# Performance work log

Hardware: AMD Instinct MI355X
Metric: run time of the kernel (lower is better)

The kernel has to match this reference:

```python
"""Hybrid decoder residual block: parallel Mamba-2 SSD mixer and differential attention, merged by per-channel sigmoid gates (Griffin-style), followed by a SwiGLU FFN. Sandwich RMSNorm around both sub-layers.

Inputs:
  x          (BATCH, SEQ, D_MODEL) float32 residual stream
  positions  (BATCH, SEQ) int32 absolute token positions (used by partial rotary)
  per-layer parameters stacked on a leading DEPTH axis
Output:
  (BATCH, SEQ, D_MODEL) float32
"""
import math
import jax, jax.numpy as jnp
from jax import lax

D_MODEL = 1024
BATCH = 8
SEQ = 2048
DEPTH = 1

SSM_EXPAND = 2
SSM_D_INNER = SSM_EXPAND * D_MODEL
SSM_HEAD_DIM = 64
SSM_N_HEADS = SSM_D_INNER // SSM_HEAD_DIM
SSM_N_GROUPS = 4
SSM_HEADS_PER_GROUP = SSM_N_HEADS // SSM_N_GROUPS
SSM_D_STATE = 128
SSM_CONV = 4
SSM_CHUNK = 128
SSM_CONV_DIM = SSM_D_INNER + 2 * SSM_N_GROUPS * SSM_D_STATE

ATT_HEAD_DIM = 64
ATT_N_HEADS = D_MODEL // (2 * ATT_HEAD_DIM)
ATT_V_DIM = 2 * ATT_HEAD_DIM
ATT_Q_BLOCK = 128
ROPE_THETA = 500000.0
ROPE_DIM = ATT_HEAD_DIM // 4

FFN_HIDDEN = ((8 * D_MODEL + 3 * 256 - 1) // (3 * 256)) * 256

RMS_EPS = 1e-6

Z_END = SSM_D_INNER
XBC_END = Z_END + SSM_CONV_DIM
DT_END = XBC_END + SSM_N_HEADS
Q_END = DT_END + 2 * ATT_N_HEADS * ATT_HEAD_DIM
K_END = Q_END + 2 * ATT_N_HEADS * ATT_HEAD_DIM
V_END = K_END + ATT_N_HEADS * ATT_V_DIM
IN_COLS = V_END + 2 * D_MODEL


def rmsnorm(x, w):
    xf = x.astype(jnp.float32)
    y = xf * lax.rsqrt(jnp.mean(xf * xf, axis=-1, keepdims=True) + RMS_EPS)
    return (y * w.astype(jnp.float32)).astype(x.dtype)


def rope_partial(x, positions):
    half = ROPE_DIM // 2
    inv_freq = ROPE_THETA ** (-jnp.arange(0, ROPE_DIM, 2, dtype=jnp.float32) / ROPE_DIM)
    ang = positions.astype(jnp.float32)[..., None] * inv_freq
    cos = jnp.cos(ang)[:, :, None, :]
    sin = jnp.sin(ang)[:, :, None, :]
    x1 = x[..., :half].astype(jnp.float32)
    x2 = x[..., half:ROPE_DIM].astype(jnp.float32)
    rot = jnp.concatenate([x1 * cos - x2 * sin, x2 * cos + x1 * sin], axis=-1)
    return jnp.concatenate([rot.astype(x.dtype), x[..., ROPE_DIM:]], axis=-1)


def causal_depthwise_conv(u, w, b):
    out = lax.conv_general_dilated(
        u, w[:, None, :].astype(u.dtype), window_strides=(1,), padding=[(SSM_CONV - 1, 0)],
        dimension_numbers=("NWC", "WIO", "NWC"), feature_group_count=u.shape[-1])
    return out + b


def ssd_chunked(xh, dt, A, Bm, Cm):
    b, S = xh.shape[0], xh.shape[1]
    nc = S // SSM_CHUNK
    G, R, P, N = SSM_N_GROUPS, SSM_HEADS_PER_GROUP, SSM_HEAD_DIM, SSM_D_STATE
    xdt = (xh * dt[..., None]).reshape(b, nc, SSM_CHUNK, G, R, P)
    dA = (dt * A).reshape(b, nc, SSM_CHUNK, G, R)
    Bc = Bm.reshape(b, nc, SSM_CHUNK, G, N)
    Cc = Cm.reshape(b, nc, SSM_CHUNK, G, N)
    a_cs = jnp.cumsum(dA, axis=2)
    causal = jnp.tril(jnp.ones((SSM_CHUNK, SSM_CHUNK), dtype=bool))
    seg = a_cs[:, :, :, None] - a_cs[:, :, None, :]
    decay = jnp.exp(jnp.where(causal[None, None, :, :, None, None], seg, -jnp.inf))
    cb = jnp.einsum("bclgn,bcsgn->bclsg", Cc, Bc)
    y_diag = jnp.einsum("bclsg,bclsgr,bcsgrp->bclgrp", cb, decay, xdt)
    decay_to_end = jnp.exp(a_cs[:, :, -1:] - a_cs)
    chunk_states = jnp.einsum("bclgn,bclgr,bclgrp->bcgrpn", Bc, decay_to_end, xdt)
    chunk_decay = jnp.exp(a_cs[:, :, -1])

    def step(h, inp):
        st, dec = inp
        return h * dec[..., None, None] + st, h

    h0 = jnp.zeros((b, G, R, P, N), dtype=chunk_states.dtype)
    _, h_in = lax.scan(step, h0, (jnp.moveaxis(chunk_states, 1, 0), jnp.moveaxis(chunk_decay, 1, 0)))
    h_in = jnp.moveaxis(h_in, 0, 1)
    y_off = jnp.einsum("bclgn,bcgrpn,bclgr->bclgrp", Cc, h_in, jnp.exp(a_cs))
    return (y_diag + y_off).reshape(b, S, SSM_N_HEADS, P)


def mamba2_mixer(z, xbc, dt_raw, conv_w, conv_b, dt_bias, a_log, d_skip, norm_w):
    b, S, _ = z.shape
    xbc = jax.nn.silu(causal_depthwise_conv(xbc, conv_w, conv_b))
    xs, Bm, Cm = jnp.split(xbc, [SSM_D_INNER, SSM_D_INNER + SSM_N_GROUPS * SSM_D_STATE], axis=-1)
    xh = xs.reshape(b, S, SSM_N_HEADS, SSM_HEAD_DIM)
    Bm = Bm.reshape(b, S, SSM_N_GROUPS, SSM_D_STATE)
    Cm = Cm.reshape(b, S, SSM_N_GROUPS, SSM_D_STATE)
    dt = jax.nn.softplus((dt_raw + dt_bias).astype(jnp.float32))
    A = -jnp.exp(a_log.astype(jnp.float32))
    y = ssd_chunked(xh, dt, A, Bm, Cm) + xh * d_skip[:, None]
    y = y.reshape(b, S, SSM_D_INNER) * jax.nn.silu(z)
    g = y.reshape(b, S, SSM_N_GROUPS, SSM_D_INNER // SSM_N_GROUPS).astype(jnp.float32)
    g = g * lax.rsqrt(jnp.mean(g * g, axis=-1, keepdims=True) + RMS_EPS)
    return (g.reshape(b, S, SSM_D_INNER) * norm_w.astype(jnp.float32)).astype(z.dtype)


def diff_attention(q, k, v, positions, lam_q1, lam_k1, lam_q2, lam_k2, subln_w, lam_init):
    b, S, _ = q.shape
    H, d = ATT_N_HEADS, ATT_HEAD_DIM
    q = rope_partial(q.reshape(b, S, 2 * H, d), positions).reshape(b, S, H, 2, d)
    k = rope_partial(k.reshape(b, S, 2 * H, d), positions).reshape(b, S, H, 2, d)
    v = v.reshape(b, S, H, ATT_V_DIM)
    lam = (jnp.exp(jnp.sum(lam_q1.astype(jnp.float32) * lam_k1.astype(jnp.float32)))
           - jnp.exp(jnp.sum(lam_q2.astype(jnp.float32) * lam_k2.astype(jnp.float32))) + lam_init)
    nb = S // ATT_Q_BLOCK
    qb = (q * (d ** -0.5)).reshape(b, nb, ATT_Q_BLOCK, H, 2, d).transpose(1, 0, 2, 3, 4, 5)
    key_pos = jnp.arange(S)

    def block(args):
        qi, i = args
        s = jnp.einsum("bqhmd,bkhmd->bhmqk", qi, k).astype(jnp.float32)
        q_pos = i * ATT_Q_BLOCK + jnp.arange(ATT_Q_BLOCK)
        mask = key_pos[None, :] <= q_pos[:, None]
        p = jax.nn.softmax(jnp.where(mask, s, -jnp.inf), axis=-1)
        w = p[:, :, 0] - lam * p[:, :, 1]
        return jnp.einsum("bhqk,bkhe->bqhe", w.astype(v.dtype), v)

    o = lax.map(block, (qb, jnp.arange(nb)))
    o = o.transpose(1, 0, 2, 3, 4).reshape(b, S, H, ATT_V_DIM)
    o = rmsnorm(o, subln_w) * (1.0 - lam_init)
    return o.reshape(b, S, H * ATT_V_DIM)


def setup_inputs(seed: int = 0) -> dict:
    key = jax.random.key(seed)
    ks = jax.random.split(key, 24)
    f32 = jnp.float32

    def nrm(k, shape, scale):
        return jax.random.normal(k, shape, f32) * scale

    def gain(k, n):
        return 1.0 + 0.02 * jax.random.normal(k, (DEPTH, n), f32)

    x = jax.random.normal(ks[0], (BATCH, SEQ, D_MODEL), f32)
    offsets = jax.random.randint(ks[1], (BATCH, 1), 0, 4096, dtype=jnp.int32)
    positions = jnp.arange(SEQ, dtype=jnp.int32)[None, :] + offsets
    u = jax.random.uniform(ks[5], (DEPTH, SSM_N_HEADS), f32)
    dt0 = jnp.exp(u * (math.log(0.1) - math.log(0.001)) + math.log(0.001))
    dt_bias = dt0 + jnp.log(-jnp.expm1(-dt0))
    a_log = jnp.log(jax.random.uniform(ks[6], (DEPTH, SSM_N_HEADS), f32, 1.0, 16.0))
    return {
        "x": x,
        "positions": positions,
        "w_in": nrm(ks[2], (DEPTH, D_MODEL, IN_COLS), D_MODEL ** -0.5),
        "conv_w": nrm(ks[3], (DEPTH, SSM_CONV, SSM_CONV_DIM), SSM_CONV ** -0.5),
        "conv_b": nrm(ks[4], (DEPTH, SSM_CONV_DIM), 0.02),
        "dt_bias": dt_bias,
        "a_log": a_log,
        "d_skip": 1.0 + 0.02 * jax.random.normal(ks[7], (DEPTH, SSM_N_HEADS), f32),
        "ssm_norm_w": gain(ks[8], SSM_D_INNER),
        "w_ssm_out": nrm(ks[9], (DEPTH, SSM_D_INNER, D_MODEL), SSM_D_INNER ** -0.5),
        "lam_q1": nrm(ks[10], (DEPTH, ATT_HEAD_DIM), 0.1),
        "lam_k1": nrm(ks[11], (DEPTH, ATT_HEAD_DIM), 0.1),
        "lam_q2": nrm(ks[12], (DEPTH, ATT_HEAD_DIM), 0.1),
        "lam_k2": nrm(ks[13], (DEPTH, ATT_HEAD_DIM), 0.1),
        "attn_subln_w": gain(ks[14], ATT_V_DIM),
        "w_attn_out": nrm(ks[15], (DEPTH, ATT_N_HEADS * ATT_V_DIM, D_MODEL), (ATT_N_HEADS * ATT_V_DIM) ** -0.5),
        "w_mix_out": nrm(ks[16], (DEPTH, D_MODEL, D_MODEL), D_MODEL ** -0.5),
        "norm_pre_mix": gain(ks[17], D_MODEL),
        "norm_post_mix": gain(ks[18], D_MODEL),
        "norm_pre_ffn": gain(ks[19], D_MODEL),
        "norm_post_ffn": gain(ks[20], D_MODEL),
        "w_ffn_gate": nrm(ks[21], (DEPTH, D_MODEL, FFN_HIDDEN), D_MODEL ** -0.5),
        "w_ffn_up": nrm(ks[22], (DEPTH, D_MODEL, FFN_HIDDEN), D_MODEL ** -0.5),
        "w_ffn_down": nrm(ks[23], (DEPTH, FFN_HIDDEN, D_MODEL), FFN_HIDDEN ** -0.5),
    }


def reference(x, positions, w_in, conv_w, conv_b, dt_bias, a_log, d_skip, ssm_norm_w, w_ssm_out,
              lam_q1, lam_k1, lam_q2, lam_k2, attn_subln_w, w_attn_out, w_mix_out,
              norm_pre_mix, norm_post_mix, norm_pre_ffn, norm_post_ffn,
              w_ffn_gate, w_ffn_up, w_ffn_down):
    for l in range(DEPTH):
        lam_init = 0.8 - 0.6 * math.exp(-0.3 * l)
        h = rmsnorm(x, norm_pre_mix[l])
        proj = h @ w_in[l]
        z, xbc, dt_raw, q, k, v, gate_logits = jnp.split(
            proj, [Z_END, XBC_END, DT_END, Q_END, K_END, V_END], axis=-1)
        y_ssm = mamba2_mixer(z, xbc, dt_raw, conv_w[l], conv_b[l], dt_bias[l], a_log[l],
                             d_skip[l], ssm_norm_w[l]) @ w_ssm_out[l]
        y_att = diff_attention(q, k, v, positions, lam_q1[l], lam_k1[l], lam_q2[l], lam_k2[l],
                               attn_subln_w[l], lam_init) @ w_attn_out[l]
        gates = jax.nn.sigmoid(gate_logits.astype(jnp.float32)).astype(x.dtype)
        g_ssm, g_att = jnp.split(gates, 2, axis=-1)
        mixed = (g_ssm * y_ssm + g_att * y_att) @ w_mix_out[l]
        x = x + rmsnorm(mixed, norm_post_mix[l])
        h = rmsnorm(x, norm_pre_ffn[l])
        f = (jax.nn.silu(h @ w_ffn_gate[l]) * (h @ w_ffn_up[l])) @ w_ffn_down[l]
        x = x + rmsnorm(f, norm_post_ffn[l])
    return x
```

## Files before the change

### kernel.hip

```cpp
#include <hip/hip_runtime.h>
#include <hip/hip_cooperative_groups.h>
#include <cstdio>
#include <cstdint>
namespace cg = cooperative_groups;

#define LAS __attribute__((address_space(3)))
typedef unsigned short bf16_t;
typedef short bf16x8 __attribute__((ext_vector_type(8)));
typedef short s16x4 __attribute__((ext_vector_type(4)));
typedef float f32x4 __attribute__((ext_vector_type(4)));
typedef float f32x16 __attribute__((ext_vector_type(16)));
typedef unsigned u32x4 __attribute__((ext_vector_type(4)));
typedef unsigned u32x2 __attribute__((ext_vector_type(2)));
typedef float f32x2_t __attribute__((ext_vector_type(2)));
typedef __bf16 bf16x2_t __attribute__((ext_vector_type(2)));
#define DI __device__ __forceinline__

DI int otid() { int t = threadIdx.x; asm volatile("" : "+v"(t)); return t; }
DI int oone() { int t = 1; asm volatile("" : "+s"(t)); return t; }
DI unsigned cvtpk(float lo, float hi) { f32x2_t v = {lo, hi}; bf16x2_t b = __builtin_convertvector(v, bf16x2_t); return __builtin_bit_cast(unsigned, b); }
DI float bflo(unsigned w) { return __uint_as_float(w << 16); }
DI float bfhi(unsigned w) { return __uint_as_float(w & 0xffff0000u); }
DI float silu_f(float x) { return x / (1.f + __expf(-x)); }
DI float sigmoid_f(float x) { return 1.f / (1.f + __expf(-x)); }
// ... 277 lines not shown
DI void rms_row_to_bf16(const float* xrow, const float* w, bf16_t* orow, int lane) {
    const f32x4* xr = (const f32x4*)xrow + lane; const f32x4* wr_ = (const f32x4*)w + lane;
    f32x4 v[4]; float s = 0.f;
#pragma unroll
    for (int j = 0; j < 4; ++j) { v[j] = xr[64 * j]; s += (v[j].x * v[j].x + v[j].y * v[j].y) + (v[j].z * v[j].z + v[j].w * v[j].w); }
    const float rstd = rsqrtf(wave_sum(s) * (1.f / DM) + EPS);
    u32x2* o8 = (u32x2*)orow + lane;
#pragma unroll
    for (int j = 0; j < 4; ++j) { const f32x4 g = wr_[64 * j]; u32x2 o; o.x = cvtpk(v[j].x * rstd * g.x, v[j].y * rstd * g.y); o.y = cvtpk(v[j].z * rstd * g.z, v[j].w * rstd * g.w); o8[64 * j] = o; }
}

DI void p0_prologue(const Params& P, LAS unsigned char* lds, int G) {
    const int tid = otid(), lane = tid & 63, wave = tid >> 6;
    LAS float* scr = (LAS float*)(lds + wave * 16384);
    const int gw = blockIdx.x * 8 + wave, NGW = G * 8;
    unsigned char* ws = P.ws;
    bf16_t* Win = (bf16_t*)(ws + WS_WIN); bf16_t* Wssm = (bf16_t*)(ws + WS_WSSM); bf16_t* Watt = (bf16_t*)(ws + WS_WATT); bf16_t* Wmix = (bf16_t*)(ws + WS_WMIX);
    bf16_t* Wgu = (bf16_t*)(ws + WS_WGU); bf16_t* Wdn = (bf16_t*)(ws + WS_WDN);
    constexpr int INC = 10272;
    constexpr int I_IN = 16 * 320, I_DT = 16, I_SSM = 32 * 32, I_ATT = 16 * 32, I_MIX = 16 * 32, I_G = 16 * 88, I_U = 16 * 88, I_D = 44 * 32;
    constexpr int NIT = I_IN + I_DT + I_SSM + I_ATT + I_MIX + I_G + I_U + I_D;
    for (int it = gw; it < NIT; it += NGW) {
        int r = it;
        if (r < I_IN) { const int kb = r / 320, nb = r % 320; const int n0 = nb * 32;
            const int src = n0 < 5120 ? n0 : n0 + 32; const int dst = n0 < 5120 ? n0 : n0 + 256;
            transpose_item(P.w_in, INC, src, kb * 64, Win, DM, dst, nullptr, scr, lane); continue; } r -= I_IN;
        if (r < I_DT) { transpose_item(P.w_in, INC, 5120, r * 64, Win, DM, 5120, nullptr, scr, lane); continue; } r -= I_DT;
        if (r < I_SSM) { const int kb = r / 32, nb = r % 32; transpose_item(P.w_ssm_out, DM, nb * 32, kb * 64, Wssm, DIN, nb * 32, P.ssm_norm_w, scr, lane); continue; } r -= I_SSM;
        if (r < I_ATT) { const int kb = r / 32, nb = r % 32; transpose_item(P.w_attn_out, DM, nb * 32, kb * 64, Watt, DM, nb * 32, nullptr, scr, lane); continue; } r -= I_ATT;
        if (r < I_MIX) { const int kb = r / 32, nb = r % 32; transpose_item(P.w_mix, DM, nb * 32, kb * 64, Wmix, DM, nb * 32, nullptr, scr, lane); continue; } r -= I_MIX;
        if (r < I_G) { const int kb = r / 88, nb = r % 88; const int n0 = nb * 32; transpose_item(P.w_gate, FFH, n0, kb * 64, Wgu, DM, 256 * (n0 >> 7) + (n0 & 127), nullptr, scr, lane); continue; } r -= I_G;
        if (r < I_U) { const int kb = r / 88, nb = r % 88; const int n0 = nb * 32; transpose_item(P.w_up, FFH, n0, kb * 64, Wgu, DM, 256 * (n0 >> 7) + 128 + (n0 & 127), nullptr, scr, lane); continue; } r -= I_U;
        { const int kb = r / 32, nb = r % 32; transpose_item(P.w_down, DM, nb * 32, kb * 64, Wdn, FFH, nb * 32, nullptr, scr, lane); }
    }
    bf16_t* XN = (bf16_t*)(ws + WS_XN);
    for (int m = gw; m < T_TOK; m += NGW) rms_row_to_bf16(P.x + (size_t)m * DM, P.n_pre_mix, XN + (size_t)m * DM, lane);
    float* ROPE = (float*)(ws + WS_ROPE);
    for (int e = blockIdx.x * 512 + tid; e < T_TOK * 8; e += G * 512) {
        const int t = e >> 3, i = e & 7;
        const float invf = i == 0 ? 1.0f : i == 1 ? 0.1939227432012558f : i == 2 ? 0.03760603070259094f : i == 3 ? 0.007292664609849453f : i == 4 ? 0.0014142135623842478f
                          : i == 5 ? 0.00027424818836152554f : i == 6 ? 5.318296098266728e-05f : 1.0313386155758053e-05f;
        const float ang = (float)P.pos[t] * invf;
        const double a = (double)ang; const double k = rint(a * 0.15915494309189535); const double rr = a - k * 6.283185307179586;
        const float rf = (float)rr;
        ROPE[t * 16 + i] = __cosf(rf); ROPE[t * 16 + 8 + i] = __sinf(rf);
    }
}

DI s16x4 trrd(const LAS unsigned char* p) { return __builtin_bit_cast(s16x4, __builtin_amdgcn_ds_read_tr16_b64_v4i16((LAS s16x4*)p)); }
DI bf16x8 cat8(s16x4 lo, s16x4 hi) { return __builtin_shufflevector(lo, hi, 0, 1, 2, 3, 4, 5, 6, 7); }
#define MFMA32(a, b, c) __builtin_amdgcn_mfma_f32_32x32x16_bf16((a), (b), (c), 0, 0, 0)
DI int crow(int i, int hi) { return (i & 3) + 8 * (i >> 2) + 4 * hi; }

constexpr int SS_BC = 272, SS_X = 144;
constexpr int L_CS = 0, L_BS = L_CS + 128 * SS_BC, L_HS = L_BS + 128 * SS_BC, L_XS = L_HS + 64 * SS_BC, L_XW = L_XS + 128 * SS_X, L_DT = L_XW + 128 * SS_X, L_DA = L_DT + 512, L_ACS = L_DA + 512, L_SSD_END = L_ACS + 512;
static_assert(L_SSD_END <= 131072, "ssd lds");

template <int R> DI void conv_load(const bf16_t* XBC, int t0, int r0, bool first, int col, u32x4 (&in)[R + 3]) {
#pragma unroll
    for (int i = 0; i < R + 3; ++i) { const int rr = r0 - 3 + i; if (first && rr < 0) in[i] = (u32x4){0u, 0u, 0u, 0u}; else in[i] = *(const u32x4*)(XBC + (size_t)(t0 + rr) * XBCW + col); }
}
template <int R> DI void conv_apply(const u32x4 (&in)[R + 3], int col, const float* conv_w, const float* conv_b, float (&outv)[R][8]) {
    float w[4][8], bsv[8];
#pragma unroll
    for (int j = 0; j < 4; ++j) { const f32x4 a = *(const f32x4*)(conv_w + j * XBCW + col), b = *(const f32x4*)(conv_w + j * XBCW + col + 4);
        w[j][0] = a.x; w[j][1] = a.y; w[j][2] = a.z; w[j][3] = a.w; w[j][4] = b.x; w[j][5] = b.y; w[j][6] = b.z; w[j][7] = b.w; }
    { const f32x4 a = *(const f32x4*)(conv_b + col), b = *(const f32x4*)(conv_b + col + 4); bsv[0] = a.x; bsv[1] = a.y; bsv[2] = a.z; bsv[3] = a.w; bsv[4] = b.x; bsv[5] = b.y; bsv[6] = b.z; bsv[7] = b.w; }
#pragma unroll
    for (int r = 0; r < R; ++r) {
#pragma unroll
        for (int c = 0; c < 8; ++c) outv[r][c] = bsv[c];
#pragma unroll
        for (int j = 0; j < 4; ++j) { const u32x4 v = in[r + j];
            outv[r][0] += w[j][0] * bflo(v.x); outv[r][1] += w[j][1] * bfhi(v.x); outv[r][2] += w[j][2] * bflo(v.y); outv[r][3] += w[j][3] * bfhi(v.y);
            outv[r][4] += w[j][4] * bflo(v.z); outv[r][5] += w[j][5] * bfhi(v.z); outv[r][6] += w[j][6] * bflo(v.w); outv[r][7] += w[j][7] * bfhi(v.w); }
#pragma unroll
        for (int c = 0; c < 8; ++c) outv[r][c] = silu_f(outv[r][c]);
    }
}

DI void p1c_prepass(const Params& P, int G) {
    const int tid = otid(), lane = tid & 63, wave = tid >> 6, r32 = lane & 31, hi = lane >> 5;
    const bf16_t* XBC = (const bf16_t*)(P.ws + WS_R96); bf16_t* BCc = (bf16_t*)P.out;
    for (int it = blockIdx.x * 512 + tid; it < (T_TOK / 8) * 128; it += G * 512) {
        const int cg8 = it & 127, seg = it >> 7; const int t0 = seg * 8; const bool first = (t0 & (SEQ - 1)) == 0;
        const int col = DIN + cg8 * 8;
        u32x4 in[11]; conv_load<8>(XBC, t0, 0, first, col, in);
        float ov[8][8]; conv_apply<8>(in, col, P.conv_w, P.conv_b, ov);
#pragma unroll
        for (int r = 0; r < 8; ++r) { u32x4 w; w.x = cvtpk(ov[r][0], ov[r][1]); w.y = cvtpk(ov[r][2], ov[r][3]); w.z = cvtpk(ov[r][4], ov[r][5]); w.w = cvtpk(ov[r][6], ov[r][7]);
            *(u32x4*)(BCc + (size_t)(t0 + r) * 1024 + cg8 * 8) = w; }
    }
    const int gw = blockIdx.x * 8 + wave;
    if ((gw & 3) == 0 && (gw >> 2) < T_TOK / 32) {
        const int rb = gw >> 2;
        const bf16_t* ap = (const bf16_t*)(P.ws + WS_XN) + (size_t)(32 * rb + r32) * DM + 8 * hi;
        const bf16_t* bp = (const bf16_t*)(P.ws + WS_WIN) + (size_t)(5120 + r32) * DM + 8 * hi;
        f32x16 acc;
#pragma unroll
        for (int i = 0; i < 16; ++i) acc[i] = 0.f;
#pragma unroll 8
        for (int ks = 0; ks < 64; ++ks) { const bf16x8 a = *(const bf16x8*)(ap + 16 * ks), bb = *(const bf16x8*)(bp + 16 * ks); acc = MFMA32(a, bb, acc); }
        float* DT = (float*)(P.ws + WS_DT); const float bias = P.dt_bias[r32];
#pragma unroll
        for (int i = 0; i < 16; ++i) { float v = acc[i] + bias; v = v > 20.f ? v : log1pf(__expf(v)); DT[(size_t)(32 * rb + crow(i, hi)) * NHS + r32] = v; }
    }
}

DI void ssd_unit(const Params& P, LAS unsigned char* lds, int b, int h, bool dostore = true) {
    const int tid = otid(), lane = tid & 63, wid = __builtin_amdgcn_readfirstlane(tid >> 6), r32 = lane & 31, hi = lane >> 5;
    const int q4 = (lane & 15) >> 2, p4 = lane & 3, g1 = (lane >> 4) & 1;
    const int g = h >> 3;
    bf16_t* ZY = (bf16_t*)(P.ws + WS_ZY); const bf16_t* XBC = (const bf16_t*)(P.ws + WS_R96); const float* DT = (const float*)(P.ws + WS_DT); const bf16_t* BCc = (const bf16_t*)P.out;
    const float Ah = -__expf(P.a_log[h]), Dh = P.d_skip[h];
    LAS float* sm_dt = (LAS float*)(lds + L_DT); LAS float* sm_acs = (LAS float*)(lds + L_ACS);
    const int pb = wid & 1, lb = wid >> 1;
    f32x16 hacc;
#pragma unroll
    for (int i = 0; i < 16; ++i) hacc[i] = 0.f;
    const int bcch = tid & 31, bcrow = tid >> 5;
    const bf16_t* bcsrc = BCc + (size_t)(b * SEQ + bcrow) * 1024 + (bcch < 16 ? g * 128 + bcch * 8 : 512 + g * 128 + (bcch - 16) * 8);
    LAS unsigned char* bcdst = lds + (bcch < 16 ? L_BS : L_CS) + bcrow * SS_BC + (bcch & 15) * 16;
    const int cgx = tid & 7, xr0 = (tid >> 3) * 2, xcol = h * 64 + cgx * 8;
    u32x4 bcr[8], xin[5]; float dt0 = 0.f, dt1 = 0.f;
#define SSD_PREFETCH(cc) do { const int t0n = b * SEQ + (cc) * 128; \
        _Pragma("unroll") for (int j = 0; j < 8; ++j) bcr[j] = *(const u32x4*)(bcsrc + (size_t)((cc) * 128 + 16 * j) * 1024); \
        conv_load<2>(XBC, t0n, xr0, (cc) == 0, xcol, xin); \
        if (wid == 0) { dt0 = DT[(size_t)(t0n + 2 * lane) * NHS + h]; dt1 = DT[(size_t)(t0n + 2 * lane + 1) * NHS + h]; } } while (0)
    SSD_PREFETCH(0);
    for (int c = 0; c < 16; ++c) {
        const int t0 = b * SEQ + c * 128;
        if (wid == 0) {
            const float e0 = dt0 * Ah, e1 = dt1 * Ah; float sc = e0 + e1;
#pragma unroll
            for (int d = 1; d < 64; d <<= 1) { const float t = __shfl_up(sc, d); if (lane >= d) sc += t; }
            sm_dt[2 * lane] = dt0; sm_dt[2 * lane + 1] = dt1; sm_acs[2 * lane] = sc - e1; sm_acs[2 * lane + 1] = sc;
        }
#pragma unroll
        for (int j = 0; j < 8; ++j) *(LAS u32x4*)(bcdst + 16 * j * SS_BC) = bcr[j];
#pragma unroll
        for (int i = 0; i < 16; ++i) { const int p = 32 * pb + crow(i, hi), n = 32 * lb + r32; *(LAS bf16_t*)(lds + L_HS + p * SS_BC + n * 2) = (bf16_t)(cvtpk(hacc[i], 0.f) & 0xffffu); }
        __syncthreads();
        const float a_end = sm_acs[127];
        { float ov[2][8]; conv_apply<2>(xin, xcol, P.conv_w, P.conv_b, ov);
#pragma unroll
            for (int r = 0; r < 2; ++r) { const int l = xr0 + r; const float wl = sm_dt[l] * __expf(a_end - sm_acs[l]);
                u32x4 w; w.x = cvtpk(ov[r][0], ov[r][1]); w.y = cvtpk(ov[r][2], ov[r][3]); w.z = cvtpk(ov[r][4], ov[r][5]); w.w = cvtpk(ov[r][6], ov[r][7]);
                *(LAS u32x4*)(lds + L_XS + l * SS_X + cgx * 16) = w;
                w.x = cvtpk(ov[r][0] * wl, ov[r][1] * wl); w.y = cvtpk(ov[r][2] * wl, ov[r][3] * wl); w.z = cvtpk(ov[r][4] * wl, ov[r][5] * wl); w.w = cvtpk(ov[r][6] * wl, ov[r][7] * wl);
                *(LAS u32x4*)(lds + L_XW + l * SS_X + cgx * 16) = w; } }
        if (c + 1 < 16) SSD_PREFETCH(c + 1);
        __syncthreads();
        bf16x8 cf[8];
#pragma unroll
        for (int ks = 0; ks < 8; ++ks) cf[ks] = *(const LAS bf16x8*)(lds + L_CS + (32 * lb + r32) * SS_BC + (16 * ks + 8 * hi) * 2);
        f32x16 acc;
#pragma unroll
        for (int i = 0; i < 16; ++i) acc[i] = 0.f;
#pragma unroll
        for (int ks = 0; ks < 8; ++ks) { const bf16x8 a = *(const LAS bf16x8*)(lds + L_HS + (32 * pb + r32) * SS_BC + (16 * ks + 8 * hi) * 2); acc = MFMA32(a, cf[ks], acc); }
        const float acs_l = sm_acs[32 * lb + r32];
        { const float ea = __expf(acs_l);
#pragma unroll
          for (int i = 0; i < 16; ++i) acc[i] *= ea; }
        for (int sb = 0; sb <= lb; ++sb) {
            f32x16 st;
#pragma unroll
            for (int i = 0; i < 16; ++i) st[i] = 0.f;
#pragma unroll
            for (int ks = 0; ks < 8; ++ks) { const bf16x8 a = *(const LAS bf16x8*)(lds + L_BS + (32 * sb + r32) * SS_BC + (16 * ks + 8 * hi) * 2); st = MFMA32(a, cf[ks], st); }
            const int l = 32 * lb + r32;
#pragma unroll
            for (int i = 0; i < 16; ++i) { const int s = 32 * sb + crow(i, hi); float v = st[i] * __expf(acs_l - sm_acs[s]) * sm_dt[s]; v = (s <= l) ? v : 0.f; if (s == l) v += Dh; st[i] = v; }
#pragma unroll
            for (int k2 = 0; k2 < 2; ++k2) {
                u32x4 mw; mw.x = cvtpk(st[8 * k2 + 0], st[8 * k2 + 1]); mw.y = cvtpk(st[8 * k2 + 2], st[8 * k2 + 3]); mw.z = cvtpk(st[8 * k2 + 4], st[8 * k2 + 5]); mw.w = cvtpk(st[8 * k2 + 6], st[8 * k2 + 7]);
                const LAS unsigned char* xp = lds + L_XS + (32 * sb + 16 * k2 + 4 * hi + q4) * SS_X + (32 * pb + 16 * g1) * 2 + 8 * p4;
                const bf16x8 a = cat8(trrd(xp), trrd(xp + 8 * SS_X));
                acc = MFMA32(a, __builtin_bit_cast(bf16x8, mw), acc);
            }
        }
        {
            const size_t trow = (size_t)(t0 + 32 * lb + r32) * DIN + h * 64 + 32 * pb + 4 * hi;
#pragma unroll
            for (int g4 = 0; g4 < 4; ++g4) { bf16_t* zp = ZY + trow + 8 * g4; const u32x2 zw = *(const u32x2*)zp;
                u32x2 o; o.x = cvtpk(acc[4 * g4 + 0] * bflo(zw.x), acc[4 * g4 + 1] * bfhi(zw.x)); o.y = cvtpk(acc[4 * g4 + 2] * bflo(zw.y), acc[4 * g4 + 3] * bfhi(zw.y));
                if (dostore) *(u32x2*)zp = o; }
        }
        { const float ee = __expf(a_end);
#pragma unroll
          for (int i = 0; i < 16; ++i) hacc[i] *= ee; }
#pragma unroll
        for (int ks = 0; ks < 8; ++ks) {
            const LAS unsigned char* xp = lds + L_XW + (16 * ks + 8 * hi + q4) * SS_X + (32 * pb + 16 * g1) * 2 + 8 * p4;
            const LAS unsigned char* bp = lds + L_BS + (16 * ks + 8 * hi + q4) * SS_BC + (32 * lb + 16 * g1) * 2 + 8 * p4;
            const bf16x8 a = cat8(trrd(xp), trrd(xp + 4 * SS_X));
            const bf16x8 bb = cat8(trrd(bp), trrd(bp + 4 * SS_BC));
            hacc = MFMA32(a, bb, hacc);
        }
        __syncthreads();
    }
#undef SSD_PREFETCH
}

constexpr int AT_KS = 144, AT_VS = 288;
constexpr int LA_K = 0, LA_V = LA_K + 2 * 64 * AT_KS, LA_ST = LA_V + 2 * 64 * AT_VS, LA_END = LA_ST + 8 * 32 * 64 * 4;
static_assert(LA_END <= 131072 - 64, "attn lds");

DI void attn_unit(const Params& P, LAS unsigned char* lds, int b, int hh, int qb, float lam, bool dostore = true) {
    const int tid = otid(), lane = tid & 63, wid = __builtin_amdgcn_readfirstlane(tid >> 6), r32 = lane & 31, hi = lane >> 5;
    const int q4 = (lane & 15) >> 2, p4 = lane & 3, g1 = (lane >> 4) & 1;
    bf16_t* QKV = (bf16_t*)(P.ws + WS_R96);
    const size_t rowbase = (size_t)b * SEQ; const int q0 = qb * 256;
    const int qmin_w = q0 + wid * 32;
    const int ntile = (q0 + 256) / 64;
    LAS unsigned* stash = (LAS unsigned*)(lds + LA_ST) + wid * 2048 + lane;
    const int krow_ = tid >> 3, kch = tid & 7, vrow = tid >> 4, vch = tid & 15;
    for (int sub = 0; sub < 2; ++sub) {
        const bf16_t* Kg = QKV + rowbase * XBCW + DM + hh * 128 + sub * 64 + kch * 8;
        const bf16_t* Vg = QKV + rowbase * XBCW + 2 * DM + hh * 128 + vch * 8;
        bf16x8 qf[4];
        { const bf16_t* Qg = QKV + (rowbase + qmin_w + r32) * XBCW + hh * 128 + sub * 64 + hi * 8;
#pragma unroll
          for (int d0 = 0; d0 < 4; ++d0) qf[d0] = *(const bf16x8*)(Qg + d0 * 16); }
        float mrun = -1e30f, lrun = 0.f;
        f32x16 o[4];
#pragma unroll
        for (int e = 0; e < 4; ++e)
#pragma unroll
            for (int i = 0; i < 16; ++i) o[e][i] = 0.f;
        u32x4 kreg, vreg0, vreg1;
        kreg = *(const u32x4*)(Kg + (size_t)krow_ * XBCW); vreg0 = *(const u32x4*)(Vg + (size_t)vrow * XBCW); vreg1 = *(const u32x4*)(Vg + (size_t)(vrow + 32) * XBCW);
        for (int j = 0; j < ntile; ++j) {
            LAS unsigned char* Ks = lds + LA_K + (j & 1) * 64 * AT_KS; LAS unsigned char* Vs = lds + LA_V + (j & 1) * 64 * AT_VS;
            *(LAS u32x4*)(Ks + krow_ * AT_KS + kch * 16) = kreg;
            *(LAS u32x4*)(Vs + vrow * AT_VS + vch * 16) = vreg0; *(LAS u32x4*)(Vs + (vrow + 32) * AT_VS + vch * 16) = vreg1;
            __syncthreads();
            if (j + 1 < ntile) { const size_t ro = (size_t)(j + 1) * 64;
                kreg = *(const u32x4*)(Kg + (ro + krow_) * XBCW); vreg0 = *(const u32x4*)(Vg + (ro + vrow) * XBCW); vreg1 = *(const u32x4*)(Vg + (ro + vrow + 32) * XBCW); }
            if (64 * j <= qmin_w + 31) {
                f32x16 s0, s1;
#pragma unroll
                for (int i = 0; i < 16; ++i) { s0[i] = 0.f; s1[i] = 0.f; }
#pragma unroll
                for (int d0 = 0; d0 < 4; ++d0) {
                    const bf16x8 a0 = *(const LAS bf16x8*)(Ks + r32 * AT_KS + (d0 * 16 + hi * 8) * 2);
                    const bf16x8 a1 = *(const LAS bf16x8*)(Ks + (32 + r32) * AT_KS + (d0 * 16 + hi * 8) * 2);
                    s0 = MFMA32(a0, qf[d0], s0); s1 = MFMA32(a1, qf[d0], s1);
                }
                if (64 * j + 63 > qmin_w) {
                    const int qg = qmin_w + r32;
#pragma unroll
                    for (int i = 0; i < 16; ++i) { const int kv = 64 * j + crow(i, hi); if (kv > qg) s0[i] = -INFINITY; if (kv + 32 > qg) s1[i] = -INFINITY; }
                }
                float mx = s0[0];
#pragma unroll
                for (int i = 1; i < 16; ++i) mx = fmaxf(mx, s0[i]);
#pragma unroll
                for (int i = 0; i < 16; ++i) mx = fmaxf(mx, s1[i]);
                mx = fmaxf(mx, __shfl_xor(mx, 32));
                const float mnew = fmaxf(mrun, mx); const float alpha = exp2f(mrun - mnew); mrun = mnew;
                float rs = 0.f;
#pragma unroll
                for (int i = 0; i < 16; ++i) { s0[i] = exp2f(s0[i] - mnew); s1[i] = exp2f(s1[i] - mnew); rs += s0[i] + s1[i]; }
                lrun = lrun * alpha + rs;
#pragma unroll
                for (int e = 0; e < 4; ++e)
#pragma unroll
                    for (int i = 0; i < 16; ++i) o[e][i] *= alpha;
                bf16x8 pf[2][2];
#pragma unroll
                for (int k2 = 0; k2 < 2; ++k2) {
                    u32x4 w; w.x = cvtpk(s0[8 * k2 + 0], s0[8 * k2 + 1]); w.y = cvtpk(s0[8 * k2 + 2], s0[8 * k2 + 3]); w.z = cvtpk(s0[8 * k2 + 4], s0[8 * k2 + 5]); w.w = cvtpk(s0[8 * k2 + 6], s0[8 * k2 + 7]);
                    pf[0][k2] = __builtin_bit_cast(bf16x8, w);
                    w.x = cvtpk(s1[8 * k2 + 0], s1[8 * k2 + 1]); w.y = cvtpk(s1[8 * k2 + 2], s1[8 * k2 + 3]); w.z = cvtpk(s1[8 * k2 + 4], s1[8 * k2 + 5]); w.w = cvtpk(s1[8 * k2 + 6], s1[8 * k2 + 7]);
                    pf[1][k2] = __builtin_bit_cast(bf16x8, w);
                }
#pragma unroll
                for (int e = 0; e < 4; ++e)
#pragma unroll
                    for (int blk = 0; blk < 2; ++blk)
#pragma unroll
                        for (int k2 = 0; k2 < 2; ++k2) {
                            const LAS unsigned char* vp = Vs + (32 * blk + 16 * k2 + 4 * hi + q4) * AT_VS + (32 * e + 16 * g1) * 2 + 8 * p4;
                            const bf16x8 a = cat8(trrd(vp), trrd(vp + 8 * AT_VS));
                            o[e] = MFMA32(a, pf[blk][k2], o[e]);
                            if (k2 == 1) __builtin_amdgcn_sched_barrier(0);
                        }
            }
        }
        const float ltot = lrun + __shfl_xor(lrun, 32); const float inv = 1.f / ltot;
        if (sub == 0) {
#pragma unroll
            for (int e = 0; e < 4; ++e)
#pragma unroll
                for (int k = 0; k < 8; ++k) stash[(e * 8 + k) * 64] = cvtpk(o[e][2 * k] * inv, o[e][2 * k + 1] * inv);
        } else {
            float ss = 0.f;
#pragma unroll
            for (int e = 0; e < 4; ++e)
#pragma unroll
                for (int k = 0; k < 8; ++k) { const unsigned w = stash[(e * 8 + k) * 64];
                    const float v0 = bflo(w) - lam * (o[e][2 * k] * inv), v1 = bfhi(w) - lam * (o[e][2 * k + 1] * inv);
                    o[e][2 * k] = v0; o[e][2 * k + 1] = v1; ss += v0 * v0 + v1 * v1; }
            ss += __shfl_xor(ss, 32);
            const float rstd = rsqrtf(ss * (1.f / 128.f) + EPS) * (1.f - LAM_INIT);
            bf16_t* Og = QKV + (rowbase + qmin_w + r32) * XBCW + hh * 128 + 4 * hi;
#pragma unroll
            for (int e = 0; e < 4; ++e)
#pragma unroll
                for (int g4 = 0; g4 < 4; ++g4) { const int ec = 32 * e + 8 * g4 + 4 * hi; const f32x4 sw = *(const f32x4*)(P.subln_w + ec);
                    u32x2 w; w.x = cvtpk(o[e][4 * g4 + 0] * rstd * sw.x, o[e][4 * g4 + 1] * rstd * sw.y); w.y = cvtpk(o[e][4 * g4 + 2] * rstd * sw.z, o[e][4 * g4 + 3] * rstd * sw.w);
                    if (dostore) *(u32x2*)(Og + 32 * e + 8 * g4) = w; }
        }
        __syncthreads();
    }
}

DI void ynorm_row(bf16_t* yrow, int lane) {
    u32x4* p = (u32x4*)yrow + lane * 4; u32x4 v[4]; float ss = 0.f;
#pragma unroll
    for (int j = 0; j < 4; ++j) { v[j] = p[j];
        const float a0 = bflo(v[j].x), a1 = bfhi(v[j].x), a2 = bflo(v[j].y), a3 = bfhi(v[j].y), a4 = bflo(v[j].z), a5 = bfhi(v[j].z), a6 = bflo(v[j].w), a7 = bfhi(v[j].w);
        ss += (a0 * a0 + a1 * a1) + (a2 * a2 + a3 * a3) + (a4 * a4 + a5 * a5) + (a6 * a6 + a7 * a7); }
    ss += __shfl_xor(ss, 1); ss += __shfl_xor(ss, 2); ss += __shfl_xor(ss, 4); ss += __shfl_xor(ss, 8);
    const float r = rsqrtf(ss * (1.f / 512.f) + EPS);
#pragma unroll
    for (int j = 0; j < 4; ++j) { u32x4 o;
        o.x = cvtpk(bflo(v[j].x) * r, bfhi(v[j].x) * r); o.y = cvtpk(bflo(v[j].y) * r, bfhi(v[j].y) * r); o.z = cvtpk(bflo(v[j].z) * r, bfhi(v[j].z) * r); o.w = cvtpk(bflo(v[j].w) * r, bfhi(v[j].w) * r);
        p[j] = o; }
}

DI void row_pass5(const float* mixed, const float* x, const float* w1, const float* w2, float* out, bf16_t* h2, int lane) {
    const f32x4* mr = (const f32x4*)mixed + lane; const f32x4* xr = (const f32x4*)x + lane;
    f32x4 v[4]; float s = 0.f;
#pragma unroll
    for (int j = 0; j < 4; ++j) { v[j] = mr[64 * j]; s += (v[j].x * v[j].x + v[j].y * v[j].y) + (v[j].z * v[j].z + v[j].w * v[j].w); }
    const float rstd = rsqrtf(wave_sum(s) * (1.f / DM) + EPS);
    float s2 = 0.f;
#pragma unroll
// ... 45 lines not shown
        __builtin_amdgcn_s_sleep(1);
        if ((++sp & 255u) == 0u) { if (xb_ld(&bar[XB_TMO])) break; if (sp > XB_SPIN_CAP) { atomicAdd(&bar[XB_TMO], 1u); break; } }
    }
    nloc = mine > 0u ? mine : 1u; nx = cnt > 0u ? cnt : 1u;
}
DI void xcd_barrier(const XcdBarrier& b) {
    asm volatile("s_waitcnt vmcnt(0)" ::: "memory");
    __syncthreads();
    if (threadIdx.x == 0) {
        unsigned* bar = b.bar;
        __builtin_amdgcn_s_waitcnt(0);
        unsigned nloc = b.st[0], nx = b.st[1];
        if (nloc == 0u) { xcd_barrier_complete(bar, b.x, nloc, nx); b.st[0] = nloc; b.st[1] = nx; }
        const unsigned old = xb_add(&bar[XB_XSUB(b.x)], 1u);
        const unsigned gen = old / nloc;
        if (old + 1u == (gen + 1u) * nloc) {
            __builtin_amdgcn_fence(__ATOMIC_RELEASE, "agent");
            asm volatile("s_waitcnt vmcnt(0)" ::: "memory");
            const unsigned og = xb_add(&bar[XB_TOP], 1u);
            const unsigned tg = og / nx;
            if (og + 1u == (tg + 1u) * nx) xb_add(&bar[XB_TOPGEN], 1u);
            else XB_SPIN(xb_ld(&bar[XB_TOPGEN]) == tg, bar);
            __builtin_amdgcn_fence(__ATOMIC_ACQUIRE, "agent");
            xb_add(&bar[XB_XGEN(b.x)], 1u);
            asm volatile("s_waitcnt vmcnt(0)" ::: "memory");
        } else {
            XB_SPIN(xb_ld(&bar[XB_XGEN(b.x)]) == gen, bar);
            __builtin_amdgcn_fence(__ATOMIC_ACQUIRE, "agent");
            asm volatile("s_waitcnt vmcnt(0)" ::: "memory");
        }
    }
    __syncthreads();
}

__global__ void __launch_bounds__(512, 2) hybrid_fwd(Params P) {
    extern __shared__ __attribute__((aligned(16))) unsigned char lds_raw[];
    LAS unsigned char* lds = (LAS unsigned char*)lds_raw;
    cg::grid_group grid = cg::this_grid();
    const int G = gridDim.x, NGW = G * 8;
#define PHASE_IDS const int tid = otid(), lane = tid & 63, wave = tid >> 6, gw = blockIdx.x * 8 + wave; (void)tid; (void)lane; (void)wave; (void)gw
    unsigned char* ws = P.ws;
    bf16_t* ZY = (bf16_t*)(ws + WS_ZY); bf16_t* R96 = (bf16_t*)(ws + WS_R96); bf16_t* XN = (bf16_t*)(ws + WS_XN);
    const bf16_t* Win = (const bf16_t*)(ws + WS_WIN); const bf16_t* Wssm = (const bf16_t*)(ws + WS_WSSM); const bf16_t* Watt = (const bf16_t*)(ws + WS_WATT);
    const bf16_t* Wmix = (const bf16_t*)(ws + WS_WMIX); const bf16_t* Wgu = (const bf16_t*)(ws + WS_WGU); const bf16_t* Wdn = (const bf16_t*)(ws + WS_WDN);
    float* DT = (float*)(ws + WS_DT); const float* ROPE = (const float*)(ws + WS_ROPE);
    bf16_t* GATES = (bf16_t*)P.out;
    float* F32 = (float*)(ws + WS_ZY);

    p0_prologue(P, lds, G);
#ifdef PROBE_P0
    __syncthreads(); p0_prologue(P, lds, G);
#endif
    { unsigned* bw = (unsigned*)(ws + WS_BAR); if (blockIdx.x == 0) for (int i = otid(); i < XCD_BAR_WORDS; i += 512) bw[i] = 0u;
      if (otid() < 2) ((volatile LAS unsigned*)(lds + 131072 + 64))[otid()] = 0u; }
    grid.sync();
    const XcdBarrier xbar = xcd_barrier_post((unsigned*)(ws + WS_BAR), (volatile LAS unsigned*)(lds + 131072 + 64));
#define GRID_BAR() xcd_barrier(xbar)
#ifdef PROBE_SYNC
    for (int i = 0; i < 10; ++i) GRID_BAR();
#endif
    { pg8::Gemm g{XN, Win, T_TOK, N1A, DM, DM}; pg8::StaticOrder S; S.init(T_TOK, N1A, G, (int)blockIdx.x);
      EpiP1a E{ZY, R96, DT, P.dt_bias};
      pg8::gemm_phase<EpiP1a, pg8::StaticOrder, true, true>(lds, g, S, E); }
    GRID_BAR();
    p1c_prepass(P, G);
    GRID_BAR();
#ifdef PROBE_SSD
    { const int one = oone(); for (int rep = 0; rep < 2; ++rep) for (int u = blockIdx.x; u < NB * NHS; u += G) ssd_unit(P, lds, u >> 5, u & 31, rep == one); }
#else
    for (int u = blockIdx.x; u < NB * NHS; u += G) ssd_unit(P, lds, u >> 5, u & 31);
#endif
    GRID_BAR();
    { pg8::Gemm g{XN, Win + (size_t)N1B_ROW0 * DM, T_TOK, N1B, DM, DM}; pg8::StaticOrder S; S.init(T_TOK, N1B, G, (int)blockIdx.x);
      EpiP1b E{R96, GATES, ROPE};
      pg8::gemm_phase<EpiP1b, pg8::StaticOrder, true, true>(lds, g, S, E); }
    GRID_BAR();
    {
        PHASE_IDS;
        LAS float* lamp = (LAS float*)(lds + 131072);
        if (wave == 0) { const float a = wave_sum(P.lq1[lane] * P.lk1[lane]), c = wave_sum(P.lq2[lane] * P.lk2[lane]); if (lane == 0) lamp[0] = expf(a) - expf(c) + LAM_INIT; }
        __syncthreads();
        const float lam = lamp[0];
#ifdef PROBE_ATT
        { const int one = oone(); for (int rep = 0; rep < 2; ++rep) for (int it = blockIdx.x; it < 256; it += G) {
            const int bh = it >> 2, s = it & 3;
            attn_unit(P, lds, bh >> 3, bh & 7, 7 - s, lam, rep == one);
            attn_unit(P, lds, bh >> 3, bh & 7, s, lam, rep == one);
        } }
#else
        for (int it = blockIdx.x; it < 256; it += G) {
            const int bh = it >> 2, s = it & 3;
            attn_unit(P, lds, bh >> 3, bh & 7, 7 - s, lam);
            attn_unit(P, lds, bh >> 3, bh & 7, s, lam);
        }
#endif
        for (int m = gw; m < T_TOK; m += NGW) ynorm_row(ZY + (size_t)m * DIN, lane);
    }
    GRID_BAR();
    { bf16_t* MIXIN = XN;
      { pg8::Gemm g{ZY, Wssm, T_TOK, DM, DIN, DIN}; pg8::StaticOrder S; S.init(T_TOK, DM, G, (int)blockIdx.x); EpiSsmOut E{MIXIN, GATES};
        pg8::gemm_phase<EpiSsmOut, pg8::StaticOrder, true, true>(lds, g, S, E); }
      { pg8::Gemm g{R96, Watt, T_TOK, DM, DM, XBCW}; pg8::StaticOrder S; S.init(T_TOK, DM, G, (int)blockIdx.x); EpiAttOut E{MIXIN, GATES};
        pg8::gemm_phase<EpiAttOut, pg8::StaticOrder, true, true>(lds, g, S, E); } }
    GRID_BAR();
    { pg8::Gemm g{XN, Wmix, T_TOK, DM, DM, DM}; pg8::StaticOrder S; S.init(T_TOK, DM, G, (int)blockIdx.x); EpiF32 E{F32};
      pg8::gemm_phase<EpiF32, pg8::StaticOrder, true, true>(lds, g, S, E); }
    GRID_BAR();
    { PHASE_IDS;
    for (int m = gw; m < T_TOK; m += NGW) row_pass5(F32 + (size_t)m * DM, P.x + (size_t)m * DM, P.n_post_mix, P.n_pre_ffn, P.out + (size_t)m * DM, XN + (size_t)m * DM, lane); }
    GRID_BAR();
    { pg8::Gemm g{XN, Wgu, T_TOK, 2 * FFH, DM, DM}; pg8::StaticOrder S; S.init(T_TOK, 2 * FFH, G, (int)blockIdx.x); EpiSwiglu E{R96};
      pg8::gemm_phase<EpiSwiglu, pg8::StaticOrder, true, true>(lds, g, S, E); }
    GRID_BAR();
    { pg8::Gemm g{R96, Wdn, T_TOK, DM, FFH, FFH}; pg8::StaticOrder S; S.init(T_TOK, DM, G, (int)blockIdx.x); EpiF32 E{F32};
      pg8::gemm_phase<EpiF32, pg8::StaticOrder, true, true>(lds, g, S, E); }
    GRID_BAR();
    { PHASE_IDS;
    for (int m = gw; m < T_TOK; m += NGW) row_pass8(F32 + (size_t)m * DM, P.n_post_ffn, P.out + (size_t)m * DM, lane); }
}

extern "C" void kernel_launch(void* const* d_in, const int* in_sizes, int n_in, void* d_out, int out_size, void* d_ws, size_t ws_size, hipStream_t stream) {
    static int grid = 0;
    if (grid == 0) {
        if (n_in != 24 || out_size != T_TOK * DM || ws_size < WS_END) { fprintf(stderr, "kernel_launch: unexpected shapes (n_in %d out %d ws %zu)\n", n_in, out_size, ws_size); grid = -1; return; }
        int dev = 0, cus = 0, per_cu = 0;
        hipGetDevice(&dev); hipDeviceGetAttribute(&cus, hipDeviceAttributeMultiprocessorCount, dev);
        hipFuncSetAttribute((const void*)hybrid_fwd, hipFuncAttributeMaxDynamicSharedMemorySize, LDS_BYTES);
        hipOccupancyMaxActiveBlocksPerMultiprocessor(&per_cu, (const void*)hybrid_fwd, 512, LDS_BYTES);
        if (per_cu < 1) { fprintf(stderr, "kernel_launch: occupancy query says %d blocks/CU\n", per_cu); per_cu = 1; }
        (void)hipGetLastError();
        grid = cus * 1;
    }
    if (grid < 0) return;
    Params p{};
    p.x = (const float*)d_in[0]; p.pos = (const int*)d_in[1]; p.w_in = (const float*)d_in[2]; p.conv_w = (const float*)d_in[3]; p.conv_b = (const float*)d_in[4];
    p.dt_bias = (const float*)d_in[5]; p.a_log = (const float*)d_in[6]; p.d_skip = (const float*)d_in[7]; p.ssm_norm_w = (const float*)d_in[8]; p.w_ssm_out = (const float*)d_in[9];
    p.lq1 = (const float*)d_in[10]; p.lk1 = (const float*)d_in[11]; p.lq2 = (const float*)d_in[12]; p.lk2 = (const float*)d_in[13]; p.subln_w = (const float*)d_in[14];
    p.w_attn_out = (const float*)d_in[15]; p.w_mix = (const float*)d_in[16]; p.n_pre_mix = (const float*)d_in[17]; p.n_post_mix = (const float*)d_in[18];
    p.n_pre_ffn = (const float*)d_in[19]; p.n_post_ffn = (const float*)d_in[20]; p.w_gate = (const float*)d_in[21]; p.w_up = (const float*)d_in[22]; p.w_down = (const float*)d_in[23];
    p.out = (float*)d_out; p.ws = (unsigned char*)d_ws;
    void* args[] = {&p};
    hipError_t e = hipLaunchCooperativeKernel((const void*)hybrid_fwd, dim3(grid), dim3(512), args, LDS_BYTES, stream);
    if (e != hipSuccess) fprintf(stderr, "cooperative launch failed: %s (grid %d)\n", hipGetErrorString(e), grid);
}
```

Baseline: 1.321 ms.

## Factor SSD off-diagonal decay, lazy attention max rescale, widen LDS strides, add phase repeat probes

In the SSD intra-chunk path, blocks strictly below the diagonal now use a factored decay: a per-source factor precomputed once per chunk times one exp per row, replacing one exp per element. Attention switches to a lazily updated reference max that folds the negative max into the MFMA accumulator init and rescales only when some lane's new max exceeds the reference by more than 8; it also uses raw exp2 intrinsics and drops a scheduling barrier. LDS strides for the SSD X tile and attention V tile are widened, presumably to reduce bank conflicts, and the scratch/barrier words are moved to the end of an LDS region enlarged to 144 KiB. Compile-time repeat loops around phases are added for timing probes. The lazy max trades exactness for fewer rescales and risks overflow or precision loss if the threshold is too loose, and the larger LDS footprint could fail if LDS_BYTES was not raised to match.

```diff
diff --git a/kernel.hip b/kernel.hip
--- a/kernel.hip
+++ b/kernel.hip
@@ -353,9 +353,9 @@
 #define MFMA32(a, b, c) __builtin_amdgcn_mfma_f32_32x32x16_bf16((a), (b), (c), 0, 0, 0)
 DI int crow(int i, int hi) { return (i & 3) + 8 * (i >> 2) + 4 * hi; }
 
-constexpr int SS_BC = 272, SS_X = 144;
-constexpr int L_CS = 0, L_BS = L_CS + 128 * SS_BC, L_HS = L_BS + 128 * SS_BC, L_XS = L_HS + 64 * SS_BC, L_XW = L_XS + 128 * SS_X, L_DT = L_XW + 128 * SS_X, L_DA = L_DT + 512, L_ACS = L_DA + 512, L_SSD_END = L_ACS + 512;
-static_assert(L_SSD_END <= 131072, "ssd lds");
+constexpr int SS_BC = 272, SS_X = 192;
+constexpr int L_CS = 0, L_BS = L_CS + 128 * SS_BC, L_HS = L_BS + 128 * SS_BC, L_XS = L_HS + 64 * SS_BC, L_XW = L_XS + 128 * SS_X, L_DT = L_XW + 128 * SS_X, L_FS = L_DT + 512, L_ACS = L_FS + 512, L_SSD_END = L_ACS + 512;
+static_assert(L_SSD_END <= 147456 - 128, "ssd lds");
 
 template <int R> DI void conv_load(const bf16_t* XBC, int t0, int r0, bool first, int col, u32x4 (&in)[R + 3]) {
 #pragma unroll
@@ -414,7 +414,7 @@
     const int g = h >> 3;
     bf16_t* ZY = (bf16_t*)(P.ws + WS_ZY); const bf16_t* XBC = (const bf16_t*)(P.ws + WS_R96); const float* DT = (const float*)(P.ws + WS_DT); const bf16_t* BCc = (const bf16_t*)P.out;
     const float Ah = -__expf(P.a_log[h]), Dh = P.d_skip[h];
-    LAS float* sm_dt = (LAS float*)(lds + L_DT); LAS float* sm_acs = (LAS float*)(lds + L_ACS);
+    LAS float* sm_dt = (LAS float*)(lds + L_DT); LAS float* sm_acs = (LAS float*)(lds + L_ACS); LAS float* sm_fs = (LAS float*)(lds + L_FS);
     const int pb = wid & 1, lb = wid >> 1;
     f32x16 hacc;
 #pragma unroll
@@ -436,6 +436,8 @@
 #pragma unroll
             for (int d = 1; d < 64; d <<= 1) { const float t = __shfl_up(sc, d); if (lane >= d) sc += t; }
             sm_dt[2 * lane] = dt0; sm_dt[2 * lane + 1] = dt1; sm_acs[2 * lane] = sc - e1; sm_acs[2 * lane + 1] = sc;
+            const float bend = __shfl(sc, lane | 15);
+            sm_fs[2 * lane] = __expf(bend - (sc - e1)) * dt0; sm_fs[2 * lane + 1] = __expf(bend - sc) * dt1;
         }
 #pragma unroll
         for (int j = 0; j < 8; ++j) *(LAS u32x4*)(bcdst + 16 * j * SS_BC) = bcr[j];
@@ -471,8 +473,14 @@
 #pragma unroll
             for (int ks = 0; ks < 8; ++ks) { const bf16x8 a = *(const LAS bf16x8*)(lds + L_BS + (32 * sb + r32) * SS_BC + (16 * ks + 8 * hi) * 2); st = MFMA32(a, cf[ks], st); }
             const int l = 32 * lb + r32;
-#pragma unroll
-            for (int i = 0; i < 16; ++i) { const int s = 32 * sb + crow(i, hi); float v = st[i] * __expf(acs_l - sm_acs[s]) * sm_dt[s]; v = (s <= l) ? v : 0.f; if (s == l) v += Dh; st[i] = v; }
+            if (sb < lb) {
+                const float fl = __expf(acs_l - sm_acs[32 * sb + 31]);
+#pragma unroll
+                for (int i = 0; i < 16; ++i) st[i] *= fl * sm_fs[32 * sb + crow(i, hi)];
+            } else {
+#pragma unroll
+                for (int i = 0; i < 16; ++i) { const int s = 32 * sb + crow(i, hi); float v = st[i] * __expf(acs_l - sm_acs[s]) * sm_dt[s]; v = (s <= l) ? v : 0.f; if (s == l) v += Dh; st[i] = v; }
+            }
 #pragma unroll
             for (int k2 = 0; k2 < 2; ++k2) {
                 u32x4 mw; mw.x = cvtpk(st[8 * k2 + 0], st[8 * k2 + 1]); mw.y = cvtpk(st[8 * k2 + 2], st[8 * k2 + 3]); mw.z = cvtpk(st[8 * k2 + 4], st[8 * k2 + 5]); mw.w = cvtpk(st[8 * k2 + 6], st[8 * k2 + 7]);
@@ -504,9 +512,9 @@
 #undef SSD_PREFETCH
 }
 
-constexpr int AT_KS = 144, AT_VS = 288;
+constexpr int AT_KS = 144, AT_VS = 320;
 constexpr int LA_K = 0, LA_V = LA_K + 2 * 64 * AT_KS, LA_ST = LA_V + 2 * 64 * AT_VS, LA_END = LA_ST + 8 * 32 * 64 * 4;
-static_assert(LA_END <= 131072 - 64, "attn lds");
+static_assert(LA_END <= 147456 - 128, "attn lds");
 
 DI void attn_unit(const Params& P, LAS unsigned char* lds, int b, int hh, int qb, float lam, bool dostore = true) {
     const int tid = otid(), lane = tid & 63, wid = __builtin_amdgcn_readfirstlane(tid >> 6), r32 = lane & 31, hi = lane >> 5;
@@ -524,7 +532,10 @@
         { const bf16_t* Qg = QKV + (rowbase + qmin_w + r32) * XBCW + hh * 128 + sub * 64 + hi * 8;
 #pragma unroll
           for (int d0 = 0; d0 < 4; ++d0) qf[d0] = *(const bf16x8*)(Qg + d0 * 16); }
-        float mrun = -1e30f, lrun = 0.f;
+        float mref = 0.f, lrun = 0.f;
+        f32x16 negm;
+#pragma unroll
+        for (int i = 0; i < 16; ++i) negm[i] = 0.f;
         f32x16 o[4];
 #pragma unroll
         for (int e = 0; e < 4; ++e)
@@ -542,33 +553,35 @@
             if (64 * j <= qmin_w + 31) {
                 f32x16 s0, s1;
 #pragma unroll
-                for (int i = 0; i < 16; ++i) { s0[i] = 0.f; s1[i] = 0.f; }
-#pragma unroll
                 for (int d0 = 0; d0 < 4; ++d0) {
                     const bf16x8 a0 = *(const LAS bf16x8*)(Ks + r32 * AT_KS + (d0 * 16 + hi * 8) * 2);
                     const bf16x8 a1 = *(const LAS bf16x8*)(Ks + (32 + r32) * AT_KS + (d0 * 16 + hi * 8) * 2);
-                    s0 = MFMA32(a0, qf[d0], s0); s1 = MFMA32(a1, qf[d0], s1);
+                    if (d0 == 0) { s0 = MFMA32(a0, qf[0], negm); s1 = MFMA32(a1, qf[0], negm); }
+                    else { s0 = MFMA32(a0, qf[d0], s0); s1 = MFMA32(a1, qf[d0], s1); }
                 }
                 if (64 * j + 63 > qmin_w) {
                     const int qg = qmin_w + r32;
 #pragma unroll
                     for (int i = 0; i < 16; ++i) { const int kv = 64 * j + crow(i, hi); if (kv > qg) s0[i] = -INFINITY; if (kv + 32 > qg) s1[i] = -INFINITY; }
                 }
-                float mx = s0[0];
-#pragma unroll
-                for (int i = 1; i < 16; ++i) mx = fmaxf(mx, s0[i]);
-#pragma unroll
-                for (int i = 0; i < 16; ++i) mx = fmaxf(mx, s1[i]);
+                float mx = fmaxf(s0[0], s1[0]);
+#pragma unroll
+                for (int i = 1; i < 16; ++i) mx = fmaxf(mx, fmaxf(s0[i], s1[i]));
                 mx = fmaxf(mx, __shfl_xor(mx, 32));
-                const float mnew = fmaxf(mrun, mx); const float alpha = exp2f(mrun - mnew); mrun = mnew;
+                if (j == 0 || __builtin_amdgcn_ballot_w64(mx > 8.f) != 0ull) {
+                    const float delta = (j == 0) ? mx : fmaxf(mx, 0.f);
+                    mref += delta; const float alpha = __builtin_amdgcn_exp2f(-delta); lrun *= alpha;
+#pragma unroll
+                    for (int i = 0; i < 16; ++i) { s0[i] -= delta; s1[i] -= delta; negm[i] = -mref; }
+#pragma unroll
+                    for (int e = 0; e < 4; ++e)
+#pragma unroll
+                        for (int i = 0; i < 16; ++i) o[e][i] *= alpha;
+                }
                 float rs = 0.f;
 #pragma unroll
-                for (int i = 0; i < 16; ++i) { s0[i] = exp2f(s0[i] - mnew); s1[i] = exp2f(s1[i] - mnew); rs += s0[i] + s1[i]; }
-                lrun = lrun * alpha + rs;
-#pragma unroll
-                for (int e = 0; e < 4; ++e)
-#pragma unroll
-                    for (int i = 0; i < 16; ++i) o[e][i] *= alpha;
+                for (int i = 0; i < 16; ++i) { s0[i] = __builtin_amdgcn_exp2f(s0[i]); s1[i] = __builtin_amdgcn_exp2f(s1[i]); rs += s0[i] + s1[i]; }
+                lrun += rs;
                 bf16x8 pf[2][2];
 #pragma unroll
                 for (int k2 = 0; k2 < 2; ++k2) {
@@ -586,7 +599,6 @@
                             const LAS unsigned char* vp = Vs + (32 * blk + 16 * k2 + 4 * hi + q4) * AT_VS + (32 * e + 16 * g1) * 2 + 8 * p4;
                             const bf16x8 a = cat8(trrd(vp), trrd(vp + 8 * AT_VS));
                             o[e] = MFMA32(a, pf[blk][k2], o[e]);
-                            if (k2 == 1) __builtin_amdgcn_sched_barrier(0);
                         }
             }
         }
@@ -738,18 +750,28 @@
     __syncthreads(); p0_prologue(P, lds, G);
 #endif
     { unsigned* bw = (unsigned*)(ws + WS_BAR); if (blockIdx.x == 0) for (int i = otid(); i < XCD_BAR_WORDS; i += 512) bw[i] = 0u;
-      if (otid() < 2) ((volatile LAS unsigned*)(lds + 131072 + 64))[otid()] = 0u; }
+      if (otid() < 2) ((volatile LAS unsigned*)(lds + LDS_BYTES - 64))[otid()] = 0u; }
     grid.sync();
-    const XcdBarrier xbar = xcd_barrier_post((unsigned*)(ws + WS_BAR), (volatile LAS unsigned*)(lds + 131072 + 64));
+    const XcdBarrier xbar = xcd_barrier_post((unsigned*)(ws + WS_BAR), (volatile LAS unsigned*)(lds + LDS_BYTES - 64));
 #define GRID_BAR() xcd_barrier(xbar)
 #ifdef PROBE_SYNC
     for (int i = 0; i < 10; ++i) GRID_BAR();
 #endif
+#ifndef REP_P1A
+#define REP_P1A 1
+#endif
+    for (int rep_ = 0; rep_ < REP_P1A; ++rep_) {
     { pg8::Gemm g{XN, Win, T_TOK, N1A, DM, DM}; pg8::StaticOrder S; S.init(T_TOK, N1A, G, (int)blockIdx.x);
       EpiP1a E{ZY, R96, DT, P.dt_bias};
       pg8::gemm_phase<EpiP1a, pg8::StaticOrder, true, true>(lds, g, S, E); }
-    GRID_BAR();
+    }
+    GRID_BAR();
+#ifndef REP_P1C
+#define REP_P1C 1
+#endif
+    for (int rep_ = 0; rep_ < REP_P1C; ++rep_) {
     p1c_prepass(P, G);
+    }
     GRID_BAR();
 #ifdef PROBE_SSD
     { const int one = oone(); for (int rep = 0; rep < 2; ++rep) for (int u = blockIdx.x; u < NB * NHS; u += G) ssd_unit(P, lds, u >> 5, u & 31, rep == one); }
@@ -763,7 +785,7 @@
     GRID_BAR();
     {
         PHASE_IDS;
-        LAS float* lamp = (LAS float*)(lds + 131072);
+        LAS float* lamp = (LAS float*)(lds + LDS_BYTES - 128);
         if (wave == 0) { const float a = wave_sum(P.lq1[lane] * P.lk1[lane]), c = wave_sum(P.lq2[lane] * P.lk2[lane]); if (lane == 0) lamp[0] = expf(a) - expf(c) + LAM_INIT; }
         __syncthreads();
         const float lam = lamp[0];
@@ -783,23 +805,48 @@
         for (int m = gw; m < T_TOK; m += NGW) ynorm_row(ZY + (size_t)m * DIN, lane);
     }
     GRID_BAR();
+#ifndef REP_P3
+#define REP_P3 1
+#endif
+    for (int rep_ = 0; rep_ < REP_P3; ++rep_) {
     { bf16_t* MIXIN = XN;
       { pg8::Gemm g{ZY, Wssm, T_TOK, DM, DIN, DIN}; pg8::StaticOrder S; S.init(T_TOK, DM, G, (int)blockIdx.x); EpiSsmOut E{MIXIN, GATES};
         pg8::gemm_phase<EpiSsmOut, pg8::StaticOrder, true, true>(lds, g, S, E); }
       { pg8::Gemm g{R96, Watt, T_TOK, DM, DM, XBCW}; pg8::StaticOrder S; S.init(T_TOK, DM, G, (int)blockIdx.x); EpiAttOut E{MIXIN, GATES};
         pg8::gemm_phase<EpiAttOut, pg8::StaticOrder, true, true>(lds, g, S, E); } }
-    GRID_BAR();
+    }
+    GRID_BAR();
+#ifndef REP_P4
+#define REP_P4 1
+#endif
+    for (int rep_ = 0; rep_ < REP_P4; ++rep_) {
     { pg8::Gemm g{XN, Wmix, T_TOK, DM, DM, DM}; pg8::StaticOrder S; S.init(T_TOK, DM, G, (int)blockIdx.x); EpiF32 E{F32};
       pg8::gemm_phase<EpiF32, pg8::StaticOrder, true, true>(lds, g, S, E); }
-    GRID_BAR();
+    }
+    GRID_BAR();
+#ifndef REP_P5
+#define REP_P5 1
+#endif
+    for (int rep_ = 0; rep_ < REP_P5; ++rep_) {
     { PHASE_IDS;
     for (int m = gw; m < T_TOK; m += NGW) row_pass5(F32 + (size_t)m * DM, P.x + (size_t)m * DM, P.n_post_mix, P.n_pre_ffn, P.out + (size_t)m * DM, XN + (size_t)m * DM, lane); }
-    GRID_BAR();
+    }
+    GRID_BAR();
+#ifndef REP_P6
+#define REP_P6 1
+#endif
+    for (int rep_ = 0; rep_ < REP_P6; ++rep_) {
     { pg8::Gemm g{XN, Wgu, T_TOK, 2 * FFH, DM, DM}; pg8::StaticOrder S; S.init(T_TOK, 2 * FFH, G, (int)blockIdx.x); EpiSwiglu E{R96};
       pg8::gemm_phase<EpiSwiglu, pg8::StaticOrder, true, true>(lds, g, S, E); }
-    GRID_BAR();
+    }
+    GRID_BAR();
+#ifndef REP_P7
+#define REP_P7 1
+#endif
+    for (int rep_ = 0; rep_ < REP_P7; ++rep_) {
     { pg8::Gemm g{R96, Wdn, T_TOK, DM, FFH, FFH}; pg8::StaticOrder S; S.init(T_TOK, DM, G, (int)blockIdx.x); EpiF32 E{F32};
       pg8::gemm_phase<EpiF32, pg8::StaticOrder, true, true>(lds, g, S, E); }
+    }
     GRID_BAR();
     { PHASE_IDS;
     for (int m = gw; m < T_TOK; m += NGW) row_pass8(F32 + (size_t)m * DM, P.n_post_ffn, P.out + (size_t)m * DM, lane); }
```

New measurement: 1.284 ms. 1.03x faster.
